# Kernel tuning notes

Measured on AMD Instinct MI355X. Metric: run time of the kernel, lower is better.

## Reference

```python
import math
import jax
import jax.numpy as jnp
from jax import lax
import numpy as np

D_MODEL = 1024
BATCH = 32
SEQ = 2048
DEPTH = 2

CHUNK = 64
Q_BLOCK = 128
ROPE_THETA = 10000.0
NORM_EPS = 1e-6

DA_HEADS = 4
DA_QK_DIM = 64
DA_V_DIM = 2 * DA_QK_DIM
DA_WIDTH = DA_HEADS * DA_V_DIM

HG_HEADS = 4
HG_DIM = 128
HG_WIDTH = HG_HEADS * HG_DIM

RW_HEADS = 8
RW_DIM = 64
RW_WIDTH = RW_HEADS * RW_DIM
RW_DECAY_LORA = 64
RW_A_LORA = 64
RW_V_LORA = 32
RW_GATE_LORA = 128
RW_GN_EPS = 64e-5
RW_COLS = (RW_WIDTH, RW_WIDTH, RW_WIDTH, RW_DECAY_LORA, RW_A_LORA, RW_GATE_LORA)
RW_SHIFT_WIDTH = sum(RW_COLS)
RW_SPLIT_IDX = tuple(np.cumsum(RW_COLS)[:-1].tolist())

N_BRANCHES = 3
FFN_HIDDEN = -(-8 * D_MODEL // (3 * 256)) * 256
ADA_WIDTH = 6 * D_MODEL

COL_SIZES = (
    2 * DA_HEADS * DA_QK_DIM, 2 * DA_HEADS * DA_QK_DIM, DA_WIDTH,
    HG_WIDTH, HG_WIDTH, HG_WIDTH, HG_WIDTH,
    RW_SHIFT_WIDTH,
    N_BRANCHES * D_MODEL,
)
IN_COLS = sum(COL_SIZES)
SPLIT_IDX = tuple(np.cumsum(COL_SIZES)[:-1].tolist())


def rms_norm(x, w, eps=NORM_EPS):
    xf = x.astype(jnp.float32)
    y = xf * lax.rsqrt(jnp.mean(xf * xf, axis=-1, keepdims=True) + eps)
    return (y * w.astype(jnp.float32)).astype(x.dtype)


def rope_tables(positions):
    inv_freq = ROPE_THETA ** (-jnp.arange(0, DA_QK_DIM, 2, dtype=jnp.float32) / DA_QK_DIM)
    ang = positions.astype(jnp.float32)[..., None] * inv_freq
    return jnp.cos(ang), jnp.sin(ang)


def apply_rope(x, cos, sin):
    cos = cos[:, :, None, None, :]
    sin = sin[:, :, None, None, :]
    x1, x2 = jnp.split(x, 2, axis=-1)
    return jnp.concatenate([x1 * cos - x2 * sin, x2 * cos + x1 * sin], axis=-1)


def diff_attention(q, k, v, cos, sin, lam_vecs, subln_w, layer_idx):
    Bn, Sn = q.shape[0], q.shape[1]
    q = apply_rope(q.reshape(Bn, Sn, DA_HEADS, 2, DA_QK_DIM).astype(jnp.float32), cos, sin) * (DA_QK_DIM ** -0.5)
    k = apply_rope(k.reshape(Bn, Sn, DA_HEADS, 2, DA_QK_DIM).astype(jnp.float32), cos, sin)
    v = v.reshape(Bn, Sn, DA_HEADS, DA_V_DIM).astype(jnp.float32)
    lam_init = 0.8 - 0.6 * math.exp(-0.3 * layer_idx)
    lv = lam_vecs.astype(jnp.float32)
    lam = jnp.exp(jnp.sum(lv[0] * lv[1])) - jnp.exp(jnp.sum(lv[2] * lv[3])) + lam_init
    outs = []
    for blk in range(Sn // Q_BLOCK):
        start = blk * Q_BLOCK
        end = start + Q_BLOCK
        s = jnp.einsum('bqhme,bkhme->bhmqk', q[:, start:end], k[:, :end])
        q_chunk = (start + jnp.arange(Q_BLOCK)) // CHUNK
        k_chunk = jnp.arange(end) // CHUNK
        allowed = k_chunk[None, :] <= q_chunk[:, None]
        p = jax.nn.softmax(jnp.where(allowed, s, -jnp.inf), axis=-1)
        pd = p[:, :, 0] - lam * p[:, :, 1]
        outs.append(jnp.einsum('bhqk,bkhd->bqhd', pd, v[:, :end]))
    o = jnp.concatenate(outs, axis=1)
    o = rms_norm(o, subln_w) * (1.0 - lam_init)
    return o.reshape(Bn, Sn, DA_WIDTH)


def hgrn2(f_pre, i_in, q_in, g_in, lb, norm_w):
    Bn, Sn = f_pre.shape[0], f_pre.shape[1]
    nc = Sn // CHUNK
    z = f_pre.astype(jnp.float32)
    lb = lb.astype(jnp.float32)
    log_f = jnp.logaddexp(jnp.log(lb), jnp.log1p(-lb) + jax.nn.log_sigmoid(z))
    key = (1.0 - lb) * jax.nn.sigmoid(-z)

    def to_chunks(t):
        return t.astype(jnp.float32).reshape(Bn, nc, CHUNK, HG_HEADS, HG_DIM).transpose(1, 0, 3, 2, 4)

    causal = jnp.tril(jnp.ones((CHUNK, CHUNK), dtype=bool))

    def chunk_step(state, inp):
        qc, kc, vc, lfc = inp
        b = jnp.cumsum(lfc, axis=2)
        rel = jnp.where(causal[:, :, None], b[:, :, :, None, :] - b[:, :, None, :, :], -jnp.inf)
        scores = jnp.einsum('bhqd,bhkd,bhqkd->bhqk', qc, kc, jnp.exp(rel))
        o_intra = jnp.einsum('bhqk,bhkv->bhqv', scores, vc)
        o_inter = jnp.einsum('bhqd,bhdv->bhqv', qc * jnp.exp(b), state)
        b_last = b[:, :, -1:, :]
        new_state = jnp.exp(b_last)[:, :, 0, :, None] * state + jnp.einsum(
            'bhkd,bhkv->bhdv', kc * jnp.exp(b_last - b), vc)
        return new_state, o_intra + o_inter

    s0 = jnp.zeros((Bn, HG_HEADS, HG_DIM, HG_DIM), jnp.float32)
    _, o = lax.scan(chunk_step, s0, (to_chunks(q_in), to_chunks(key), to_chunks(i_in), to_chunks(log_f)))
    o = o.transpose(1, 0, 3, 2, 4).reshape(Bn, Sn, HG_HEADS, HG_DIM)
    g = jax.nn.silu(g_in.astype(jnp.float32)).reshape(Bn, Sn, HG_HEADS, HG_DIM)
    return (rms_norm(o, norm_w) * g).reshape(Bn, Sn, HG_WIDTH)


def rwkv7(u, mu, w0, w2, a0, a2, g2, k_k, k_a, r_k, gn_w, gn_b, v_first, v_res):
    Bn, Sn = u.shape[0], u.shape[1]
    u = u.astype(jnp.float32)
    u_prev = jnp.pad(u, ((0, 0), (1, 0), (0, 0)))[:, :-1]
    u = u + (u_prev - u) * mu
    r, k, v, w_lo, a_lo, g_lo = jnp.split(u, RW_SPLIT_IDX, axis=-1)
    w = -jax.nn.softplus(-(w0 + jnp.tanh(w_lo) @ w2)) - 0.5
    decay = jnp.exp(-jnp.exp(w))
    a = jax.nn.sigmoid(a0 + a_lo @ a2)
    g = jax.nn.sigmoid(g_lo) @ g2
    if v_res is None:
        v_first = v
    else:
        v0, v1, v2 = v_res
        v = v + (v_first - v) * jax.nn.sigmoid(v0 + (v @ v1) @ v2)

    def heads(t):
        return t.reshape(Bn, Sn, RW_HEADS, RW_DIM)

    kk = heads(k * k_k)
    kk = kk * lax.rsqrt(jnp.maximum(jnp.sum(kk * kk, axis=-1, keepdims=True), 1e-24))
    k = k * (1.0 + (a - 1.0) * k_a)
    r_h, k_h, v_h, w_h, a_h = heads(r), heads(k), heads(v), heads(decay), heads(a)

    def step(state, inp):
        r_t, w_t, k_t, v_t, kk_t, a_t = inp
        sa = jnp.einsum('bhvk,bhk->bhv', state, -kk_t)
        state = (state * w_t[:, :, None, :] + sa[..., None] * (kk_t * a_t)[:, :, None, :]
                 + v_t[..., None] * k_t[:, :, None, :])
        return state, jnp.einsum('bhvk,bhk->bhv', state, r_t)

    s0 = jnp.zeros((Bn, RW_HEADS, RW_DIM, RW_DIM), jnp.float32)
    xs = tuple(t.transpose(1, 0, 2, 3) for t in (r_h, w_h, k_h, v_h, kk, a_h))
    _, o = lax.scan(step, s0, xs)
    o = o.transpose(1, 0, 2, 3)
    mean = jnp.mean(o, axis=-1, keepdims=True)
    var = jnp.mean(jnp.square(o - mean), axis=-1, keepdims=True)
    o = (o - mean) * lax.rsqrt(var + RW_GN_EPS) * gn_w.reshape(RW_HEADS, RW_DIM) + gn_b.reshape(RW_HEADS, RW_DIM)
    o = o + jnp.sum(r_h * k_h * r_k, axis=-1, keepdims=True) * v_h
    return o.reshape(Bn, Sn, RW_WIDTH) * g, v_first


def setup_inputs(seed: int = 0) -> dict:
    key = jax.random.key(seed)
    keys = jax.random.split(key, 40)
    counter = [0]

    def nk():
        counter[0] += 1
        return keys[counter[0] - 1]

    def normal(shape, scale):
        return jax.random.normal(nk(), shape, jnp.float32) * scale

    L, D = DEPTH, D_MODEL
    x = normal((BATCH, SEQ, D), 1.0)
    c = normal((BATCH, D), 1.0)
    offset = jax.random.randint(nk(), (BATCH, 1), 0, 1024, dtype=jnp.int32)
    positions = offset + jnp.arange(SEQ, dtype=jnp.int32)[None, :]
    return {
        "x": x,
        "c": c,
        "positions": positions,
        "ada_w": normal((L, D, ADA_WIDTH), 0.5 * D ** -0.5),
        "ada_b": normal((L, ADA_WIDTH), 0.01),
        "norm_mix_w": 1.0 + normal((L, D), 0.05),
        "norm_ffn_w": 1.0 + normal((L, D), 0.05),
        "w_in": normal((L, D, IN_COLS), D ** -0.5),
        "da_lambda": normal((L, 4, DA_QK_DIM), 0.1),
        "da_subln_w": 1.0 + normal((L, DA_V_DIM), 0.05),
        "hg_lb": normal((L, HG_WIDTH), 0.5),
        "hg_norm_w": 1.0 + normal((L, HG_DIM), 0.05),
        "rw_mu": jax.random.uniform(nk(), (L, RW_SHIFT_WIDTH), jnp.float32, 0.0, 1.0),
        "rw_w0": jax.random.uniform(nk(), (L, RW_WIDTH), jnp.float32, -6.0, -1.0),
        "rw_w2": normal((L, RW_DECAY_LORA, RW_WIDTH), RW_DECAY_LORA ** -0.5),
        "rw_a0": normal((L, RW_WIDTH), 0.1),
        "rw_a2": normal((L, RW_A_LORA, RW_WIDTH), RW_A_LORA ** -0.5),
        "rw_g2": normal((L, RW_GATE_LORA, RW_WIDTH), RW_GATE_LORA ** -0.5),
        "rw_k_k": 0.85 + normal((L, RW_WIDTH), 0.05),
        "rw_k_a": 1.0 + normal((L, RW_WIDTH), 0.05),
        "rw_r_k": normal((L, RW_HEADS, RW_DIM), 0.1),
        "rw_gn_w": 1.0 + normal((L, RW_WIDTH), 0.05),
        "rw_gn_b": normal((L, RW_WIDTH), 0.01),
        "rw_v0": normal((L - 1, RW_WIDTH), 0.1),
        "rw_v1": normal((L - 1, RW_WIDTH, RW_V_LORA), RW_WIDTH ** -0.5),
        "rw_v2": normal((L - 1, RW_V_LORA, RW_WIDTH), RW_V_LORA ** -0.5),
        "w_branch_a": normal((L, DA_WIDTH, D), DA_WIDTH ** -0.5),
        "w_branch_b": normal((L, HG_WIDTH, D), HG_WIDTH ** -0.5),
        "w_branch_c": normal((L, RW_WIDTH, D), RW_WIDTH ** -0.5),
        "w_out": normal((L, D, D), D ** -0.5),
        "ffn_w_in": normal((L, D, 2 * FFN_HIDDEN), D ** -0.5),
        "ffn_w_out": normal((L, FFN_HIDDEN, D), FFN_HIDDEN ** -0.5),
        "final_norm_w": 1.0 + normal((D,), 0.05),
    }


def reference(x, c, positions, ada_w, ada_b, norm_mix_w, norm_ffn_w, w_in, da_lambda, da_subln_w,
              hg_lb, hg_norm_w, rw_mu, rw_w0, rw_w2, rw_a0, rw_a2, rw_g2, rw_k_k, rw_k_a, rw_r_k,
              rw_gn_w, rw_gn_b, rw_v0, rw_v1, rw_v2, w_branch_a, w_branch_b, w_branch_c, w_out,
              ffn_w_in, ffn_w_out, final_norm_w):
    dt = x.dtype
    cos, sin = rope_tables(positions)
    lb_all = jnp.cumsum(jax.nn.softmax(hg_lb.astype(jnp.float32), axis=0), axis=0)
    lb_all = lb_all - lb_all[0]
    c_act = jax.nn.silu(c.astype(jnp.float32))
    v_first = None
    for l in range(DEPTH):
        ada = c_act @ ada_w[l].astype(jnp.float32) + ada_b[l].astype(jnp.float32)
        shift1, scale1, gate1, shift2, scale2, gate2 = [t[:, None, :] for t in jnp.split(ada, 6, axis=-1)]

        h = rms_norm(x, norm_mix_w[l]).astype(jnp.float32) * (1.0 + scale1) + shift1
        u = h.astype(dt) @ w_in[l]
        da_q, da_k, da_v, hg_f, hg_i, hg_q, hg_g, rw_u, gates = jnp.split(u, SPLIT_IDX, axis=-1)
        o_a = diff_attention(da_q, da_k, da_v, cos, sin, da_lambda[l], da_subln_w[l], l)
        o_b = hgrn2(hg_f, hg_i, hg_q, hg_g, lb_all[l], hg_norm_w[l])
        v_res = None if l == 0 else (rw_v0[l - 1], rw_v1[l - 1], rw_v2[l - 1])
        o_c, v_first = rwkv7(rw_u, rw_mu[l], rw_w0[l], rw_w2[l], rw_a0[l], rw_a2[l], rw_g2[l],
                             rw_k_k[l], rw_k_a[l], rw_r_k[l], rw_gn_w[l], rw_gn_b[l], v_first, v_res)
        g_a, g_b, g_c = jnp.split(jax.nn.sigmoid(gates.astype(jnp.float32)), N_BRANCHES, axis=-1)
        merged = g_a * (o_a @ w_branch_a[l]) + g_b * (o_b @ w_branch_b[l]) + g_c * (o_c @ w_branch_c[l])
        mix = merged.astype(dt) @ w_out[l]
        x = x + (gate1 * mix).astype(dt)

# ... rest of the reference not shown
```

## Files before the change

kernel.hip:

```cpp
#include <hip/hip_runtime.h>
#include <hip/hip_cooperative_groups.h>
#include <stdint.h>
#include <cstdio>
namespace cg = cooperative_groups;

typedef unsigned short bf16_t;
typedef short bf16x8 __attribute__((ext_vector_type(8)));
typedef float f32x4 __attribute__((ext_vector_type(4)));
typedef float f32x2 __attribute__((ext_vector_type(2)));
#define DEV __device__ __forceinline__
#define PHASE __device__ __forceinline__

#ifndef SINGLE_LAUNCH
#define SINGLE_LAUNCH 1
#endif

constexpr int T_TOK = 65536, DM = 1024, SEQ = 2048, US = 4864, ADAW = 6144, FFH = 2816;
constexpr size_t WIN = 0, WBA = 8650752, WBB = 9175040, WBC = 9699328, WOUT = 10223616, WFI = 11272192,
                 WFO = 17039360, WLAYER = 19922944;
constexpr int SMEM_BYTES = 80896;
constexpr int NPHASE = 20;

struct Params {
  const float* x; const float* c; const int* pos;
// ... 12 lines not shown
DEV float hi16(unsigned v) { return __uint_as_float(v & 0xFFFF0000u); }
#define UNPACK8(v, f) { f[0]=lo16(v.x); f[1]=hi16(v.x); f[2]=lo16(v.y); f[3]=hi16(v.y); f[4]=lo16(v.z); f[5]=hi16(v.z); f[6]=lo16(v.w); f[7]=hi16(v.w); }
#define PACK8(f) make_uint4(pack2(f[0],f[1]), pack2(f[2],f[3]), pack2(f[4],f[5]), pack2(f[6],f[7]))
template <int CTRL> DEV float dpp(float x) { return __int_as_float(__builtin_amdgcn_update_dpp(0, __float_as_int(x), CTRL, 0xF, 0xF, true)); }
DEV float red8_sum(float x) { x += dpp<0xB1>(x); x += dpp<0x4E>(x); x += dpp<0x141>(x); return x; }
DEV float red16_sum(float x) { x = red8_sum(x); x += dpp<0x140>(x); return x; }
DEV float red16_max(float x) { x = fmaxf(x, dpp<0xB1>(x)); x = fmaxf(x, dpp<0x4E>(x)); x = fmaxf(x, dpp<0x141>(x)); x = fmaxf(x, dpp<0x140>(x)); return x; }
DEV float wave_sum(float x) {
#pragma unroll
  for (int o = 32; o >= 1; o >>= 1) x += __shfl_xor(x, o, 64);
  return x;
}
DEV int opaque_tid() { int t = threadIdx.x; asm volatile("" : "+v"(t)); return t; }
DEV bf16x8 as_frag(uint4 v) { union { uint4 u; bf16x8 b; } c; c.u = v; return c.b; }
#define MFMA(a, b, c) __builtin_amdgcn_mfma_f32_16x16x32_bf16(a, b, c, 0, 0, 0)

template <int NT>
DEV void gemm_tile(const int tid, const bf16_t* A, int lda, const bf16_t* B, int ldb, int K, char* smem,
                   f32x4 (&acc)[4][NT]) {
  constexpr int BN = NT * 32;
  constexpr int LS = 64;
  bf16_t* As = (bf16_t*)smem;
  bf16_t* Bs = As + 2 * 128 * LS;
  const int lane = tid & 63, wave = tid >> 6, wr = wave >> 1, wc = wave & 1;
  const int fr = lane & 15, fq = lane >> 4;
  constexpr int NB = BN * 8 / 256;
#pragma unroll
  for (int m = 0; m < 4; ++m)
#pragma unroll
    for (int n = 0; n < NT; ++n) acc[m][n] = (f32x4){0.f, 0.f, 0.f, 0.f};
  const int nk = K >> 6;
  const int lrow = tid >> 3, lcc = tid & 7;
  const bf16_t* Ap = A + (size_t)lrow * lda + ((lcc ^ (lrow & 7)) * 8);
  const bf16_t* Bp = B + (size_t)lrow * ldb + ((lcc ^ (lrow & 7)) * 8);
  const size_t a32 = (size_t)32 * lda, b32 = (size_t)32 * ldb;
  const int rofs0 = (fq ^ (fr & 7)) * 8, rofs1 = rofs0 ^ 32;
#define GT_DMA(buf, koff)                                                                                    \
  {                                                                                                          \
    bf16_t* Ad = As + (buf) * 128 * LS + tid * 8;                                                            \
    bf16_t* Bd = Bs + (buf) * BN * LS + tid * 8;                                                             \
    _Pragma("unroll") for (int i = 0; i < 4; ++i)                                                            \
      __builtin_amdgcn_global_load_lds((const unsigned*)(Ap + i * a32 + (koff)), (unsigned*)(Ad + i * 32 * LS), 16, 0, 0); \
    _Pragma("unroll") for (int i = 0; i < NB; ++i)                                                           \
      __builtin_amdgcn_global_load_lds((const unsigned*)(Bp + i * b32 + (koff)), (unsigned*)(Bd + i * 32 * LS), 16, 0, 0); \
  }
  GT_DMA(0, 0)
  asm volatile("s_waitcnt vmcnt(0)" ::: "memory");
  __syncthreads();
  for (int kt = 0; kt < nk; ++kt) {
    const int buf = kt & 1;
    if (kt + 1 < nk) GT_DMA(buf ^ 1, (kt + 1) * 64)
    const bf16_t* Ab = As + buf * 128 * LS + (wr * 64 + fr) * LS;
    const bf16_t* Bb = Bs + buf * BN * LS + (wc * (NT * 16) + fr) * LS;
#pragma unroll
    for (int ks = 0; ks < 2; ++ks) {
      const int ro = ks ? rofs1 : rofs0;
      bf16x8 af[4], bfr[NT];
#pragma unroll
      for (int m = 0; m < 4; ++m) af[m] = *(const bf16x8*)(Ab + m * 16 * LS + ro);
#pragma unroll
      for (int n = 0; n < NT; ++n) bfr[n] = *(const bf16x8*)(Bb + n * 16 * LS + ro);
#pragma unroll
      for (int m = 0; m < 4; ++m)
#pragma unroll
        for (int n = 0; n < NT; ++n) acc[m][n] = MFMA(af[m], bfr[n], acc[m][n]);
    }
    asm volatile("s_waitcnt vmcnt(0)" ::: "memory");
    __syncthreads();
  }
#undef GT_DMA
}

template <int NT>
DEV void stage_acc(const int tid, float* Cs, const f32x4 (&acc)[4][NT]) {
  constexpr int LDC = NT * 32 + 4;
  const int lane = tid & 63, wave = tid >> 6, wr = wave >> 1, wc = wave & 1, fr = lane & 15, fq = lane >> 4;
#pragma unroll
  for (int m = 0; m < 4; ++m)
#pragma unroll
    for (int n = 0; n < NT; ++n)
#pragma unroll
      for (int j = 0; j < 4; ++j) Cs[(wr * 64 + m * 16 + fq * 4 + j) * LDC + wc * (NT * 16) + n * 16 + fr] = acc[m][n][j];
}

DEV bool tile_for(int it, int nM, int nN, int& tm, int& tn) {
  const int nx = gridDim.x >> 3;
  const int xcd = blockIdx.x & 7, local = blockIdx.x >> 3;
  const long id = ((long)it * 8 + xcd) * nx + local;
  if (local >= nx || id >= (long)nM * nN) return false;
  const int per_group = 8 * nN;
  const int g = (int)(id / per_group), r = (int)(id % per_group);
  tn = r >> 3; tm = g * 8 + (r & 7);
  return true;
}

PHASE void phase_prep(const Params& p, char* smem) {
  const int tid = opaque_tid();
  if (blockIdx.x == 0 && tid < 8) p.counters[tid] = 0u;
  if (blockIdx.x == 0) for (int i = tid; i < 3456; i += 256) p.counters[256 + i] = 0u;
  float* tile = (float*)smem;
  const int NCONV = 2 * 4864, NADA = 192;
  for (int item0 = blockIdx.x; item0 < NCONV + NADA; item0 += gridDim.x) {
    const int item = (item0 < NADA) ? (NCONV + item0) : (item0 - NADA);
    if (item < NCONV) {
      const int l = item / 4864; int r = item % 4864;
      const float* src; int K, Nsrc, nT, perm = 0; size_t dst;
      if (r < 2112) { src = p.w_in + (size_t)l * 1024 * 8448; K = 1024; Nsrc = 8448; dst = WIN; nT = 132; }
      else if (r < 2240) { r -= 2112; src = p.w_br_a + (size_t)l * 512 * 1024; K = 512; Nsrc = 1024; dst = WBA; nT = 16; }
      else if (r < 2368) { r -= 2240; src = p.w_br_b + (size_t)l * 512 * 1024; K = 512; Nsrc = 1024; dst = WBB; nT = 16; }
      else if (r < 2496) { r -= 2368; src = p.w_br_c + (size_t)l * 512 * 1024; K = 512; Nsrc = 1024; dst = WBC; nT = 16; }
      else if (r < 2752) { r -= 2496; src = p.w_out + (size_t)l * 1024 * 1024; K = 1024; Nsrc = 1024; dst = WOUT; nT = 16; }
      else if (r < 4160) { r -= 2752; src = p.ffn_w_in + (size_t)l * 1024 * 5632; K = 1024; Nsrc = 5632; dst = WFI; nT = 88; perm = 1; }
      else { r -= 4160; src = p.ffn_w_out + (size_t)l * 2816 * 1024; K = 2816; Nsrc = 1024; dst = WFO; nT = 16; }
      const int kt = r / nT, nt = r % nT;
      const int colbase = perm ? ((nt & 1) * FFH + 64 * (nt >> 1)) : nt * 64;
      __syncthreads();
#pragma unroll
      for (int i = 0; i < 16; ++i) {
        const int k = i * 4 + (tid >> 6), j = tid & 63;
        tile[k * 65 + j] = src[(size_t)(kt * 64 + k) * Nsrc + colbase + j];
      }
      __syncthreads();
      const int row = tid >> 2, kc = (tid & 3) * 16;
      float f[16];
#pragma unroll
      for (int i = 0; i < 16; ++i) f[i] = tile[(kc + i) * 65 + row];
      bf16_t* d = p.wt + (size_t)l * WLAYER + dst + (size_t)(nt * 64 + row) * K + kt * 64 + kc;
      *(uint4*)d = make_uint4(pack2(f[0], f[1]), pack2(f[2], f[3]), pack2(f[4], f[5]), pack2(f[6], f[7]));
      *(uint4*)(d + 8) = make_uint4(pack2(f[8], f[9]), pack2(f[10], f[11]), pack2(f[12], f[13]), pack2(f[14], f[15]));
    } else {
      const int a = item - NCONV;
      const int l = a / 96, r = a % 96, ntile = r >> 2, bg = r & 3;
      float* cact = (float*)smem;
      __syncthreads();
      for (int i = tid; i < 8 * 1024; i += 256) {
        const float cv = p.c[(size_t)(bg * 8 + (i >> 10)) * DM + (i & 1023)];
        cact[i] = cv * sigm(cv);
      }
      __syncthreads();
      const int n = ntile * 256 + tid;
      const float* W = p.ada_w + (size_t)l * DM * ADAW + n;
      float acc[8];
#pragma unroll
      for (int b = 0; b < 8; ++b) acc[b] = 0.f;
      for (int k0 = 0; k0 < DM; k0 += 16) {
        float w[16];
#pragma unroll
        for (int kk = 0; kk < 16; ++kk) w[kk] = W[(size_t)(k0 + kk) * ADAW];
#pragma unroll
        for (int kk = 0; kk < 16; ++kk)
#pragma unroll
          for (int b = 0; b < 8; ++b) acc[b] += cact[b * 1024 + k0 + kk] * w[kk];
      }
      const float bias = p.ada_b[l * ADAW + n];
#pragma unroll
      for (int b = 0; b < 8; ++b) p.ada[((size_t)l * 32 + bg * 8 + b) * ADAW + n] = acc[b] + bias;
    }
  }
}

PHASE void phase_norm(const float* __restrict__ x, const float* __restrict__ w, const float* __restrict__ ada_l,
                    int shift_off, int scale_off, bf16_t* __restrict__ h) {
  const int tid = opaque_tid();
  const int lane = tid & 63, wave = tid >> 6;
  for (int row = blockIdx.x * 4 + wave; row < T_TOK; row += gridDim.x * 4) {
    const float* xr = x + (size_t)row * DM;
    float4 v[4]; float ss = 0.f;
#pragma unroll
    for (int i = 0; i < 4; ++i) { v[i] = *(const float4*)(xr + i * 256 + lane * 4); ss += v[i].x * v[i].x + v[i].y * v[i].y + v[i].z * v[i].z + v[i].w * v[i].w; }
    ss = wave_sum(ss);
    const float rstd = rsqrtf(ss * (1.f / DM) + 1e-6f);
    const float* ad = ada_l + (size_t)(row / SEQ) * ADAW;
#pragma unroll
    for (int i = 0; i < 4; ++i) {
      const int col = i * 256 + lane * 4;
      const float4 ww = *(const float4*)(w + col), sc = *(const float4*)(ad + scale_off + col), sh = *(const float4*)(ad + shift_off + col);
      const float o0 = v[i].x * rstd * ww.x * (1.f + sc.x) + sh.x, o1 = v[i].y * rstd * ww.y * (1.f + sc.y) + sh.y;
      const float o2 = v[i].z * rstd * ww.z * (1.f + sc.z) + sh.z, o3 = v[i].w * rstd * ww.w * (1.f + sc.w) + sh.w;
      *(uint2*)(h + (size_t)row * DM + col) = make_uint2(pack2(o0, o1), pack2(o2, o3));
    }
  }
}

PHASE void phase_final(float* __restrict__ x, const float* __restrict__ w) {
  const int tid = opaque_tid();
  const int lane = tid & 63, wave = tid >> 6;
  for (int row = blockIdx.x * 4 + wave; row < T_TOK; row += gridDim.x * 4) {
    float* xr = x + (size_t)row * DM;
    float4 v[4]; float ss = 0.f;
#pragma unroll
    for (int i = 0; i < 4; ++i) { v[i] = *(const float4*)(xr + i * 256 + lane * 4); ss += v[i].x * v[i].x + v[i].y * v[i].y + v[i].z * v[i].z + v[i].w * v[i].w; }
    ss = wave_sum(ss);
    const float rstd = rsqrtf(ss * (1.f / DM) + 1e-6f);
#pragma unroll
    for (int i = 0; i < 4; ++i) {
      const int col = i * 256 + lane * 4;
      const float4 ww = *(const float4*)(w + col);
      *(float4*)(xr + col) = make_float4(v[i].x * rstd * ww.x, v[i].y * rstd * ww.y, v[i].z * rstd * ww.z, v[i].w * rstd * ww.w);
    }
  }
}

PHASE void phase_gemm_in(const Params& p, int l, char* smem) {
  const bf16_t* Wt = p.wt + (size_t)l * WLAYER + WIN;
  float* Cs = (float*)smem;
  const int tid = opaque_tid();
  for (int it = 0;; ++it) {
    int tm, tn;
    if (!tile_for(it, 512, 42, tm, tn)) break;
    f32x4 acc[4][4];
    gemm_tile<4>(tid, p.h + (size_t)tm * 128 * DM, DM, Wt + (size_t)tn * 128 * DM, DM, DM, smem, acc);
    stage_acc<4>(tid, Cs, acc);
    __syncthreads();
    const size_t row0 = (size_t)tm * 128;
    if (tn < 8) {
      const float qs = (tn < 4) ? 0.125f : 1.f;
      const int ch = tid & 15, g = ch >> 3, cc = ch & 7;
      if (cc < 4) {
#pragma unroll 1
        for (int i = 0; i < 8; ++i) {
          const int r = (tid >> 4) + i * 16;
          const float pos = (float)p.pos[row0 + r];
          const float* c1 = Cs + r * 132 + g * 64 + cc * 8;
          float o1[8], o2[8];
#pragma unroll
          for (int e = 0; e < 8; ++e) {
            const float x1 = c1[e], x2 = c1[32 + e];
            const float inv = exp2f(-(float)(cc * 8 + e) * 0.41524101186092029f);
            float rev = pos * inv * 0.15915494309189535f;
            rev -= rintf(rev);
            const float s = __builtin_amdgcn_sinf(rev), c = __builtin_amdgcn_cosf(rev);
            o1[e] = (x1 * c - x2 * s) * qs; o2[e] = (x2 * c + x1 * s) * qs;
          }
          bf16_t* d = p.u + (row0 + r) * US + tn * 128 + g * 64 + cc * 8;
          *(uint4*)d = PACK8(o1);
          *(uint4*)(d + 32) = PACK8(o2);
        }
      }
    } else if (tn < 12) {
      const int b = (int)(row0 / SEQ), s0 = (int)(row0 % SEQ), vc0 = (tn - 8) * 128;
      const int rch = tid & 15;
#pragma unroll 1
      for (int i = 0; i < 8; ++i) {
        const int c = (tid >> 4) + i * 16;
        float f[8];
#pragma unroll
        for (int j = 0; j < 8; ++j) f[j] = Cs[(rch * 8 + j) * 132 + c];
        *(uint4*)(p.vT + ((size_t)b * 512 + vc0 + c) * SEQ + s0 + rch * 8) = PACK8(f);
      }
    } else {
      const int ch = tid & 15;
#pragma unroll 1
      for (int i = 0; i < 8; ++i) {
        const int r = (tid >> 4) + i * 16;
        const float4 a = *(const float4*)(Cs + r * 132 + ch * 8), b = *(const float4*)(Cs + r * 132 + ch * 8 + 4);
        *(uint4*)(p.u + (row0 + r) * US + tn * 128 - 512 + ch * 8) = make_uint4(pack2(a.x, a.y), pack2(a.z, a.w), pack2(b.x, b.y), pack2(b.z, b.w));
      }
    }
    __syncthreads();
  }
}

PHASE void phase_vlo(const Params& p, int l, char* smem) {
  float* vs = (float*)smem;
  const int tid = opaque_tid();
  const float* mu = p.rw_mu + (size_t)l * 1792 + 1024;
  const float* v1 = p.rw_v1;
  for (int item = blockIdx.x; item < T_TOK / 32; item += gridDim.x) {
    const size_t tok0 = (size_t)item * 32;
    __syncthreads();
#pragma unroll 1
    for (int i = 0; i < 8; ++i) {
      const int c = tid + i * 256;
      const int t = c >> 6, cc = c & 63;
      const size_t tok = tok0 + t;
      const uint4 cur = *(const uint4*)(p.u + tok * US + 3072 + 1024 + cc * 8);
      uint4 prv = make_uint4(0, 0, 0, 0);
      if ((tok % SEQ) != 0) prv = *(const uint4*)(p.u + (tok - 1) * US + 3072 + 1024 + cc * 8);
      float a[8], b[8];
      UNPACK8(cur, a); UNPACK8(prv, b);
#pragma unroll
      for (int e = 0; e < 8; ++e) vs[t * 512 + cc * 8 + e] = a[e] + (b[e] - a[e]) * mu[cc * 8 + e];
    }
    __syncthreads();
    const int j = tid & 31, tg = tid >> 5;
    float acc[4] = {0.f, 0.f, 0.f, 0.f};
    for (int k0 = 0; k0 < 512; k0 += 16) {
      float w[16];
#pragma unroll
      for (int kk = 0; kk < 16; ++kk) w[kk] = v1[(k0 + kk) * 32 + j];
#pragma unroll
      for (int kk = 0; kk < 16; ++kk)
#pragma unroll
        for (int i = 0; i < 4; ++i) acc[i] += vs[(tg * 4 + i) * 512 + k0 + kk] * w[kk];
    }
#pragma unroll
    for (int i = 0; i < 4; ++i) p.vlo[(tok0 + tg * 4 + i) * 32 + j] = acc[i];
  }
}

PHASE void att_item(const Params& p, int l, int item, char* smem) {
  const int qc = 31 - (item >> 7);
  const int bh = item & 127, b = bh >> 2, h = bh & 3;
  const int tid = opaque_tid(), lane = tid & 63, wave = tid >> 6, fr = lane & 15, fq = lane >> 4;
  const int m = wave >> 1, rh = wave & 1;
  bf16_t* Ks = (bf16_t*)smem;
  bf16_t* Vt = Ks + 2 * 64 * 72;
  bf16_t* Ps = Vt + 128 * 72;
  float* Ox = (float*)smem;
  const size_t tok0 = (size_t)b * SEQ + (size_t)qc * 64;
  const float* lv = p.da_lambda + (size_t)l * 256;
  float d1 = 0.f, d2 = 0.f;
  for (int i = 0; i < 64; ++i) { d1 += lv[i] * lv[64 + i]; d2 += lv[128 + i] * lv[192 + i]; }
  const float lam_init = 0.8f - 0.6f * __expf(-0.3f * (float)l);
  const float lam = __expf(d1) - __expf(d2) + lam_init;

  bf16x8 qf[2][2];
#pragma unroll
  for (int mt = 0; mt < 2; ++mt)
#pragma unroll
    for (int ks = 0; ks < 2; ++ks)
      qf[mt][ks] = *(const bf16x8*)(p.u + (tok0 + rh * 32 + mt * 16 + fr) * US + h * 128 + m * 64 + ks * 32 + fq * 8);
  f32x4 o[2][8];
  float mx[2][4], ls[2][4];
#pragma unroll
  for (int mt = 0; mt < 2; ++mt) {
#pragma unroll
    for (int n = 0; n < 8; ++n) o[mt][n] = (f32x4){0.f, 0.f, 0.f, 0.f};
#pragma unroll
    for (int j = 0; j < 4; ++j) { mx[mt][j] = -1e30f; ls[mt][j] = 0.f; }
  }
  bf16_t* Pw = Ps + wave * 32 * 72;
  for (int kt = 0; kt <= qc; ++kt) {
    __syncthreads();
#pragma unroll
    for (int i = 0; i < 4; ++i) {
      const int c = tid + i * 256;
      const int mm = c >> 9, key = (c >> 3) & 63, cc = c & 7;
      *(uint4*)(Ks + (mm * 64 + key) * 72 + cc * 8) =
          *(const uint4*)(p.u + ((size_t)b * SEQ + kt * 64 + key) * US + 512 + h * 128 + mm * 64 + cc * 8);
    }
#pragma unroll
// ... 497 lines not shown

PHASE void phase_mix(const Params& p, int l, char* smem) {
  int* sitem = (int*)(smem + SMEM_BYTES - 16);
  const int tid0 = opaque_tid();
  while (true) {
    __syncthreads();
    if (tid0 == 0) *sitem = (int)atomicAdd(p.counters + l * 4 + 0, 1u);
    __syncthreads();
    const int item = *sitem;
    if (item >= 256) break;
    rwkv_item(p, l, item, smem);
  }
  while (true) {
    __syncthreads();
    if (tid0 == 0) *sitem = (int)atomicAdd(p.counters + l * 4 + 1, 1u);
    __syncthreads();
    const int item = *sitem;
    if (item >= 128) break;
    hgrn_item(p, l, item, smem);
  }
  while (true) {
    __syncthreads();
    if (tid0 == 0) *sitem = (int)atomicAdd(p.counters + l * 4 + 2, 1u);
    __syncthreads();
    const int item = *sitem;
    if (item >= 4096) break;
    att_item(p, l, item, smem);
  }
}

PHASE void phase_merge(const Params& p, int l, char* smem) {
  const bf16_t* Wl = p.wt + (size_t)l * WLAYER;
  float* Cs = (float*)smem;
  const int tid = opaque_tid();
  for (int it = 0;; ++it) {
    int tm, tn;
    if (!tile_for(it, 512, 16, tm, tn)) break;
    const size_t row0 = (size_t)tm * 128;
    f32x4 acc[4][2], G[4][2], M[4][2];
#pragma unroll
    for (int m = 0; m < 4; ++m)
#pragma unroll
      for (int n = 0; n < 2; ++n) M[m][n] = (f32x4){0.f, 0.f, 0.f, 0.f};
#pragma unroll 1
    for (int br = 0; br < 3; ++br) {
      gemm_tile<2>(tid, p.h + row0 * DM, DM, Wl + WIN + (size_t)(5376 + br * 1024 + tn * 64) * DM, DM, DM, smem, acc);
#pragma unroll
      for (int m = 0; m < 4; ++m)
#pragma unroll
        for (int n = 0; n < 2; ++n)
#pragma unroll
          for (int j = 0; j < 4; ++j) G[m][n][j] = sigm(acc[m][n][j]);
      const int aoff = (br == 0) ? 0 : (br == 1 ? 2560 : 3072);
      const size_t woff = (br == 0) ? WBA : (br == 1 ? WBB : WBC);
      gemm_tile<2>(tid, p.u + row0 * US + aoff, US, Wl + woff + (size_t)(tn * 64) * 512, 512, 512, smem, acc);
#pragma unroll
      for (int m = 0; m < 4; ++m)
#pragma unroll
        for (int n = 0; n < 2; ++n)
#pragma unroll
          for (int j = 0; j < 4; ++j) M[m][n][j] += G[m][n][j] * acc[m][n][j];
    }
    stage_acc<2>(tid, Cs, M);
    __syncthreads();
    {
      const int ch = tid & 7;
#pragma unroll 1
      for (int i = 0; i < 4; ++i) {
        const int r = (tid >> 3) + i * 32;
        const float4 a = *(const float4*)(Cs + r * 68 + ch * 8), b = *(const float4*)(Cs + r * 68 + ch * 8 + 4);
        *(uint4*)(p.u + (row0 + r) * US + 1024 + tn * 64 + ch * 8) = make_uint4(pack2(a.x, a.y), pack2(a.z, a.w), pack2(b.x, b.y), pack2(b.z, b.w));
      }
    }
    __syncthreads();
  }
}

PHASE void phase_gemm_res(const bf16_t* A, int lda, const bf16_t* Wt, int K, const float* xin, float* xout,
                        const float* ada_l, int gate_off, char* smem) {
  float* Cs = (float*)smem;
  const int tid = opaque_tid();
  for (int it = 0;; ++it) {
    int tm, tn;
    if (!tile_for(it, 512, 8, tm, tn)) break;
    const size_t row0 = (size_t)tm * 128;
    f32x4 acc[4][4];
    gemm_tile<4>(tid, A + row0 * lda, lda, Wt + (size_t)(tn * 128) * K, K, K, smem, acc);
    stage_acc<4>(tid, Cs, acc);
    __syncthreads();
    const float* gate = ada_l + (size_t)(row0 / SEQ) * ADAW + gate_off + tn * 128;
    const int c4 = (tid & 31) * 4;
    const float4 gv = *(const float4*)(gate + c4);
#pragma unroll 1
    for (int i = 0; i < 16; ++i) {
      const int r = (tid >> 5) + i * 8;
      const float4 cv = *(const float4*)(Cs + r * 132 + c4);
      const size_t off = (row0 + r) * DM + tn * 128 + c4;
      const float4 xv = *(const float4*)(xin + off);
      *(float4*)(xout + off) = make_float4(xv.x + gv.x * cv.x, xv.y + gv.y * cv.y, xv.z + gv.z * cv.z, xv.w + gv.w * cv.w);
    }
    __syncthreads();
  }
}

PHASE void phase_ffn_in(const Params& p, int l, char* smem) {
  const bf16_t* Wt = p.wt + (size_t)l * WLAYER + WFI;
  float* Cs = (float*)smem;
  const int tid = opaque_tid();
  for (int it = 0;; ++it) {
    int tm, tn;
    if (!tile_for(it, 512, 44, tm, tn)) break;
    const size_t row0 = (size_t)tm * 128;
    f32x4 acc[4][4];
    gemm_tile<4>(tid, p.h + row0 * DM, DM, Wt + (size_t)(tn * 128) * DM, DM, DM, smem, acc);
    stage_acc<4>(tid, Cs, acc);
    __syncthreads();
    const int ch = tid & 7;
#pragma unroll 1
    for (int i = 0; i < 4; ++i) {
      const int r = (tid >> 3) + i * 32;
      const float* cp = Cs + r * 132 + ch * 8;
      float o[8];
#pragma unroll
      for (int e = 0; e < 8; ++e) { const float g = cp[e], uu = cp[64 + e]; o[e] = g * sigm(g) * uu; }
      *(uint4*)(p.u + (row0 + r) * FFH + tn * 64 + ch * 8) = PACK8(o);
    }
    __syncthreads();
  }
}

#define XB_TMO      128
#define XB_XCNT(j)  (256  + 64 * (j))
#define XB_XSUB(j)  (1280 + 64 * (j))
#define XB_XGEN(j)  (2304 + 64 * (j))
#define XB_TOP      3328
#define XB_TOPGEN   3392
#define XCD_BAR_WORDS 3456
#define XB_SPIN_CAP (1u << 18)
#define LAS __attribute__((address_space(3)))
DEV unsigned xb_ld(unsigned* p) { return __hip_atomic_load(p, __ATOMIC_RELAXED, __HIP_MEMORY_SCOPE_AGENT); }
DEV unsigned xb_add(unsigned* p, unsigned v) { return __hip_atomic_fetch_add(p, v, __ATOMIC_RELAXED, __HIP_MEMORY_SCOPE_AGENT); }
DEV unsigned xb_xcc_id() { return (unsigned)__builtin_amdgcn_s_getreg((3 << 11) | 20) & 0xFu; }
#define XB_SPIN(cond, bar) do { unsigned _sp = 0; while (cond) { __builtin_amdgcn_s_sleep(1); \
    if ((++_sp & 255u) == 0u) { if (xb_ld(&(bar)[XB_TMO])) break; if (_sp > XB_SPIN_CAP) { atomicAdd(&(bar)[XB_TMO], 1u); break; } } } } while (0)
struct XcdBarrier { unsigned* bar; unsigned x; volatile LAS unsigned* st; };
DEV XcdBarrier xcd_barrier_post(unsigned* bar, volatile LAS unsigned* st) {
  XcdBarrier b; b.bar = bar; b.x = xb_xcc_id(); b.st = st;
  if (threadIdx.x == 0) (void)xb_add(&bar[XB_XCNT(b.x)], 1u);
  return b;
}
DEV void xcd_barrier_complete(unsigned* bar, unsigned x, unsigned& nloc, unsigned& nx) {
  const unsigned G = gridDim.x * gridDim.y * gridDim.z;
  unsigned sum, cnt, mine, sp = 0u;
  for (;;) {
    sum = 0u; cnt = 0u; mine = 0u;
#pragma unroll
    for (unsigned j = 0; j < 16; ++j) { const unsigned c = xb_ld(&bar[XB_XCNT(j)]); sum += c; cnt += (c > 0u) ? 1u : 0u; mine = (j == x) ? c : mine; }
    if (sum == G) break;
    __builtin_amdgcn_s_sleep(1);
    if ((++sp & 255u) == 0u) { if (xb_ld(&bar[XB_TMO])) break; if (sp > XB_SPIN_CAP) { atomicAdd(&bar[XB_TMO], 1u); break; } }
  }
  nloc = mine > 0u ? mine : 1u; nx = cnt > 0u ? cnt : 1u;
}
DEV void xcd_barrier(const XcdBarrier& b) {
  asm volatile("s_waitcnt vmcnt(0)" ::: "memory");
  __syncthreads();
  if (threadIdx.x == 0) {
    unsigned* bar = b.bar;
    __builtin_amdgcn_s_waitcnt(0);
    unsigned nloc = b.st[0], nx = b.st[1];
    if (nloc == 0u) { xcd_barrier_complete(bar, b.x, nloc, nx); b.st[0] = nloc; b.st[1] = nx; }
    const unsigned old = xb_add(&bar[XB_XSUB(b.x)], 1u);
    const unsigned gen = old / nloc;
    if (old + 1u == (gen + 1u) * nloc) {
      __builtin_amdgcn_fence(__ATOMIC_RELEASE, "agent");
      asm volatile("s_waitcnt vmcnt(0)" ::: "memory");
      const unsigned og = xb_add(&bar[XB_TOP], 1u);
      const unsigned tg = og / nx;
      if (og + 1u == (tg + 1u) * nx) xb_add(&bar[XB_TOPGEN], 1u);
      else XB_SPIN(xb_ld(&bar[XB_TOPGEN]) == tg, bar);
      __builtin_amdgcn_fence(__ATOMIC_ACQUIRE, "agent");
      xb_add(&bar[XB_XGEN(b.x)], 1u);
      asm volatile("s_waitcnt vmcnt(0)" ::: "memory");
    } else {
      XB_SPIN(xb_ld(&bar[XB_XGEN(b.x)]) == gen, bar);
      __builtin_amdgcn_fence(__ATOMIC_ACQUIRE, "agent");
      asm volatile("s_waitcnt vmcnt(0)" ::: "memory");
    }
  }
  __syncthreads();
}

__global__ void __launch_bounds__(256, 2) mega(Params p_in, int ph_lo, int ph_hi) {
  extern __shared__ __attribute__((aligned(16))) char smem[];
  cg::grid_group grid = cg::this_grid();
  const Params& p = p_in;
  bool first = true;
#define RUN(ph) if ((ph) >= ph_lo && (ph) < ph_hi)
  unsigned epoch = 0;
  __shared__ unsigned xb_words[4];
  if (threadIdx.x < 4) xb_words[threadIdx.x] = 0u;
  __syncthreads();
  XcdBarrier xb;
  xb.bar = p.counters + 256; xb.x = 0u; xb.st = (volatile LAS unsigned*)xb_words;
#define SYNC { if (!first) { ++epoch; if (epoch == 1) { grid.sync(); xb = xcd_barrier_post(p.counters + 256, (volatile LAS unsigned*)xb_words); } else xcd_barrier(xb); } first = false; }
  RUN(0) { SYNC; phase_prep(p, smem); }
#pragma unroll 1
  for (int l = 0; l < 2; ++l) {
    const int base = 1 + 9 * l;
    const float* ada_l = p.ada + (size_t)l * 32 * ADAW;
// ... 67 lines not shown
```

Baseline: 12.16 ms.

## Use 256x128 GEMM tiles for input, residual and FFN-in projections

```diff
diff --git a/kernel.hip b/kernel.hip
--- a/kernel.hip
+++ b/kernel.hip
@@ -118,6 +118,81 @@
 #pragma unroll
       for (int j = 0; j < 4; ++j) Cs[(wr * 64 + m * 16 + fq * 4 + j) * LDC + wc * (NT * 16) + n * 16 + fr] = acc[m][n][j];
 }
+
+DEV void gemm_tile256(const int tid, const bf16_t* A, int lda, const bf16_t* B, int ldb, int K, char* smem,
+                      f32x4 (&acc)[8][4]) {
+  bf16_t* As = (bf16_t*)smem;
+  bf16_t* Bs = As + 3 * 8192;
+  const int lane = tid & 63, wave = tid >> 6, wr = wave >> 1, wc = wave & 1;
+  const int fr = lane & 15, fq = lane >> 4;
+#pragma unroll
+  for (int m = 0; m < 8; ++m)
+#pragma unroll
+    for (int n = 0; n < 4; ++n) acc[m][n] = (f32x4){0.f, 0.f, 0.f, 0.f};
+  const int nk = K >> 5;
+  const int drow = tid >> 2, dphys = tid & 3, dg = (0 - (tid >> 4)) & 3;
+  const bf16_t* Ap = A + (size_t)drow * lda + ((dphys ^ dg) * 8);
+  const bf16_t* Bp = B + (size_t)drow * ldb + ((dphys ^ dg) * 8);
+  const size_t a64 = (size_t)64 * lda, b64 = (size_t)64 * ldb;
+  const int rofs = (fq ^ ((0 - (fr >> 2)) & 3)) * 8;
+#define G2_DMA(st, kk)                                                                                        \
+  {                                                                                                           \
+    bf16_t* Ad = As + (st) * 8192 + tid * 8;                                                                  \
+    bf16_t* Bd = Bs + (st) * 4096 + tid * 8;                                                                  \
+    _Pragma("unroll") for (int i = 0; i < 4; ++i)                                                             \
+      __builtin_amdgcn_global_load_lds((const unsigned*)(Ap + i * a64 + (kk) * 32), (unsigned*)(Ad + i * 2048), 16, 0, 0); \
+    _Pragma("unroll") for (int i = 0; i < 2; ++i)                                                             \
+      __builtin_amdgcn_global_load_lds((const unsigned*)(Bp + i * b64 + (kk) * 32), (unsigned*)(Bd + i * 2048), 16, 0, 0); \
+  }
+  G2_DMA(0, 0)
+  G2_DMA(1, 1)
+  int st = 0;
+  for (int kt = 0; kt < nk; ++kt) {
+    if (kt + 1 < nk) asm volatile("s_waitcnt vmcnt(6)" ::: "memory");
+    else asm volatile("s_waitcnt vmcnt(0)" ::: "memory");
+    __builtin_amdgcn_s_barrier();
+    asm volatile("" ::: "memory");
+    const int s2 = (st >= 1) ? st - 1 : 2;
+    const bool pf = (kt + 2 < nk);
+    bf16_t* Ad = As + s2 * 8192 + tid * 8;
+    bf16_t* Bd = Bs + s2 * 4096 + tid * 8;
+    const bf16_t* Asrc = Ap + (kt + 2) * 32;
+    const bf16_t* Bsrc = Bp + (kt + 2) * 32;
+    const bf16_t* Ab = As + st * 8192 + (wr * 128 + fr) * 32 + rofs;
+    const bf16_t* Bb = Bs + st * 4096 + (wc * 64 + fr) * 32 + rofs;
+    bf16x8 bfr[4], af[4];
+#pragma unroll
+    for (int n = 0; n < 4; ++n) bfr[n] = *(const bf16x8*)(Bb + n * 512);
+#pragma unroll
+    for (int m = 0; m < 4; ++m) af[m] = *(const bf16x8*)(Ab + m * 512);
+#pragma unroll
+    for (int m = 0; m < 8; ++m) {
+#pragma unroll
+      for (int n = 0; n < 4; ++n) acc[m][n] = MFMA(af[m & 3], bfr[n], acc[m][n]);
+      if (m + 4 < 8) af[m & 3] = *(const bf16x8*)(Ab + (m + 4) * 512);
+      if (pf) {
+        if (m < 4) __builtin_amdgcn_global_load_lds((const unsigned*)(Asrc + m * a64), (unsigned*)(Ad + m * 2048), 16, 0, 0);
+        else if (m < 6) __builtin_amdgcn_global_load_lds((const unsigned*)(Bsrc + (m - 4) * b64), (unsigned*)(Bd + (m - 4) * 2048), 16, 0, 0);
+      }
+      __builtin_amdgcn_sched_barrier(0);
+    }
+    st = (st == 2) ? 0 : st + 1;
+  }
+#undef G2_DMA
+  __syncthreads();
+}
+
+template <int PS>
+DEV void stage_half(const int tid, float* Cs, const f32x4 (&acc)[8][4]) {
+  const int lane = tid & 63, wave = tid >> 6, wr = wave >> 1, wc = wave & 1, fr = lane & 15, fq = lane >> 4;
+#pragma unroll
+  for (int m = 0; m < 4; ++m)
+#pragma unroll
+    for (int n = 0; n < 4; ++n)
+#pragma unroll
+      for (int j = 0; j < 4; ++j) Cs[(wr * 64 + m * 16 + fq * 4 + j) * 132 + wc * 64 + n * 16 + fr] = acc[PS * 4 + m][n][j];
+}
+#define RMAP(r, ps) ((((r) >> 6) << 7) + (ps) * 64 + ((r) & 63))
 
 DEV bool tile_for(int it, int nM, int nN, int& tm, int& tn) {
   const int nx = gridDim.x >> 3;
@@ -243,57 +318,61 @@
   const int tid = opaque_tid();
   for (int it = 0;; ++it) {
     int tm, tn;
-    if (!tile_for(it, 512, 42, tm, tn)) break;
-    f32x4 acc[4][4];
-    gemm_tile<4>(tid, p.h + (size_t)tm * 128 * DM, DM, Wt + (size_t)tn * 128 * DM, DM, DM, smem, acc);
-    stage_acc<4>(tid, Cs, acc);
-    __syncthreads();
-    const size_t row0 = (size_t)tm * 128;
-    if (tn < 8) {
-      const float qs = (tn < 4) ? 0.125f : 1.f;
-      const int ch = tid & 15, g = ch >> 3, cc = ch & 7;
-      if (cc < 4) {
+    if (!tile_for(it, 256, 42, tm, tn)) break;
+    f32x4 acc[8][4];
+    gemm_tile256(tid, p.h + (size_t)tm * 256 * DM, DM, Wt + (size_t)tn * 128 * DM, DM, DM, smem, acc);
+    const size_t row0 = (size_t)tm * 256;
+#pragma unroll
+    for (int ps = 0; ps < 2; ++ps) {
+      if (ps == 0) stage_half<0>(tid, Cs, acc); else stage_half<1>(tid, Cs, acc);
+      __syncthreads();
+      if (tn < 8) {
+        const float qs = (tn < 4) ? 0.125f : 1.f;
+        const int ch = tid & 15, g = ch >> 3, cc = ch & 7;
+        if (cc < 4) {
+#pragma unroll 1
+          for (int i = 0; i < 8; ++i) {
+            const int r = (tid >> 4) + i * 16;
+            const size_t grow = row0 + RMAP(r, ps);
+            const float pos = (float)p.pos[grow];
+            const float* c1 = Cs + r * 132 + g * 64 + cc * 8;
+            float o1[8], o2[8];
+#pragma unroll
+            for (int e = 0; e < 8; ++e) {
+              const float x1 = c1[e], x2 = c1[32 + e];
+              const float inv = exp2f(-(float)(cc * 8 + e) * 0.41524101186092029f);
+              float rev = pos * inv * 0.15915494309189535f;
+              rev -= rintf(rev);
+              const float sn = __builtin_amdgcn_sinf(rev), cs = __builtin_amdgcn_cosf(rev);
+              o1[e] = (x1 * cs - x2 * sn) * qs; o2[e] = (x2 * cs + x1 * sn) * qs;
+            }
+            bf16_t* d = p.u + grow * US + tn * 128 + g * 64 + cc * 8;
+            *(uint4*)d = PACK8(o1);
+            *(uint4*)(d + 32) = PACK8(o2);
+          }
+        }
+      } else if (tn < 12) {
+        const int b = (int)(row0 / SEQ), s0 = (int)(row0 % SEQ), vc0 = (tn - 8) * 128;
+        const int rch = tid & 15;
+#pragma unroll 1
+        for (int i = 0; i < 8; ++i) {
+          const int c = (tid >> 4) + i * 16;
+          float f[8];
+#pragma unroll
+          for (int j = 0; j < 8; ++j) f[j] = Cs[(rch * 8 + j) * 132 + c];
+          *(uint4*)(p.vT + ((size_t)b * 512 + vc0 + c) * SEQ + s0 + RMAP(rch * 8, ps)) = PACK8(f);
+        }
+      } else {
+        const int ch = tid & 15;
 #pragma unroll 1
         for (int i = 0; i < 8; ++i) {
           const int r = (tid >> 4) + i * 16;
-          const float pos = (float)p.pos[row0 + r];
-          const float* c1 = Cs + r * 132 + g * 64 + cc * 8;
-          float o1[8], o2[8];
-#pragma unroll
-          for (int e = 0; e < 8; ++e) {
-            const float x1 = c1[e], x2 = c1[32 + e];
-            const float inv = exp2f(-(float)(cc * 8 + e) * 0.41524101186092029f);
-            float rev = pos * inv * 0.15915494309189535f;
-            rev -= rintf(rev);
-            const float s = __builtin_amdgcn_sinf(rev), c = __builtin_amdgcn_cosf(rev);
-            o1[e] = (x1 * c - x2 * s) * qs; o2[e] = (x2 * c + x1 * s) * qs;
-          }
-          bf16_t* d = p.u + (row0 + r) * US + tn * 128 + g * 64 + cc * 8;
-          *(uint4*)d = PACK8(o1);
-          *(uint4*)(d + 32) = PACK8(o2);
+          const float4 a = *(const float4*)(Cs + r * 132 + ch * 8), b = *(const float4*)(Cs + r * 132 + ch * 8 + 4);
+          *(uint4*)(p.u + (row0 + RMAP(r, ps)) * US + tn * 128 - 512 + ch * 8) = make_uint4(pack2(a.x, a.y), pack2(a.z, a.w), pack2(b.x, b.y), pack2(b.z, b.w));
         }
       }
-    } else if (tn < 12) {
-      const int b = (int)(row0 / SEQ), s0 = (int)(row0 % SEQ), vc0 = (tn - 8) * 128;
-      const int rch = tid & 15;
-#pragma unroll 1
-      for (int i = 0; i < 8; ++i) {
-        const int c = (tid >> 4) + i * 16;
-        float f[8];
-#pragma unroll
-        for (int j = 0; j < 8; ++j) f[j] = Cs[(rch * 8 + j) * 132 + c];
-        *(uint4*)(p.vT + ((size_t)b * 512 + vc0 + c) * SEQ + s0 + rch * 8) = PACK8(f);
-      }
-    } else {
-      const int ch = tid & 15;
-#pragma unroll 1
-      for (int i = 0; i < 8; ++i) {
-        const int r = (tid >> 4) + i * 16;
-        const float4 a = *(const float4*)(Cs + r * 132 + ch * 8), b = *(const float4*)(Cs + r * 132 + ch * 8 + 4);
-        *(uint4*)(p.u + (row0 + r) * US + tn * 128 - 512 + ch * 8) = make_uint4(pack2(a.x, a.y), pack2(a.z, a.w), pack2(b.x, b.y), pack2(b.z, b.w));
-      }
-    }
-    __syncthreads();
+      __syncthreads();
+    }
   }
 }
 
@@ -957,24 +1036,27 @@
   const int tid = opaque_tid();
   for (int it = 0;; ++it) {
     int tm, tn;
-    if (!tile_for(it, 512, 8, tm, tn)) break;
-    const size_t row0 = (size_t)tm * 128;
-    f32x4 acc[4][4];
-    gemm_tile<4>(tid, A + row0 * lda, lda, Wt + (size_t)(tn * 128) * K, K, K, smem, acc);
-    stage_acc<4>(tid, Cs, acc);
-    __syncthreads();
+    if (!tile_for(it, 256, 8, tm, tn)) break;
+    const size_t row0 = (size_t)tm * 256;
+    f32x4 acc[8][4];
+    gemm_tile256(tid, A + row0 * lda, lda, Wt + (size_t)(tn * 128) * K, K, K, smem, acc);
     const float* gate = ada_l + (size_t)(row0 / SEQ) * ADAW + gate_off + tn * 128;
     const int c4 = (tid & 31) * 4;
     const float4 gv = *(const float4*)(gate + c4);
+#pragma unroll
+    for (int ps = 0; ps < 2; ++ps) {
+      if (ps == 0) stage_half<0>(tid, Cs, acc); else stage_half<1>(tid, Cs, acc);
+      __syncthreads();
 #pragma unroll 1
-    for (int i = 0; i < 16; ++i) {
-      const int r = (tid >> 5) + i * 8;
-      const float4 cv = *(const float4*)(Cs + r * 132 + c4);
-      const size_t off = (row0 + r) * DM + tn * 128 + c4;
-      const float4 xv = *(const float4*)(xin + off);
-      *(float4*)(xout + off) = make_float4(xv.x + gv.x * cv.x, xv.y + gv.y * cv.y, xv.z + gv.z * cv.z, xv.w + gv.w * cv.w);
-    }
-    __syncthreads();
+      for (int i = 0; i < 16; ++i) {
+        const int r = (tid >> 5) + i * 8;
+        const float4 cv = *(const float4*)(Cs + r * 132 + c4);
+        const size_t off = (row0 + RMAP(r, ps)) * DM + tn * 128 + c4;
+        const float4 xv = *(const float4*)(xin + off);
+        *(float4*)(xout + off) = make_float4(xv.x + gv.x * cv.x, xv.y + gv.y * cv.y, xv.z + gv.z * cv.z, xv.w + gv.w * cv.w);
+      }
+      __syncthreads();
+    }
   }
 }
 
@@ -984,23 +1066,26 @@
   const int tid = opaque_tid();
   for (int it = 0;; ++it) {
     int tm, tn;
-    if (!tile_for(it, 512, 44, tm, tn)) break;
-    const size_t row0 = (size_t)tm * 128;
-    f32x4 acc[4][4];
-    gemm_tile<4>(tid, p.h + row0 * DM, DM, Wt + (size_t)(tn * 128) * DM, DM, DM, smem, acc);
-    stage_acc<4>(tid, Cs, acc);
-    __syncthreads();
+    if (!tile_for(it, 256, 44, tm, tn)) break;
+    const size_t row0 = (size_t)tm * 256;
+    f32x4 acc[8][4];
+    gemm_tile256(tid, p.h + row0 * DM, DM, Wt + (size_t)(tn * 128) * DM, DM, DM, smem, acc);
     const int ch = tid & 7;
+#pragma unroll
+    for (int ps = 0; ps < 2; ++ps) {
+      if (ps == 0) stage_half<0>(tid, Cs, acc); else stage_half<1>(tid, Cs, acc);
+      __syncthreads();
 #pragma unroll 1
-    for (int i = 0; i < 4; ++i) {
-      const int r = (tid >> 3) + i * 32;
-      const float* cp = Cs + r * 132 + ch * 8;
-      float o[8];
-#pragma unroll
-      for (int e = 0; e < 8; ++e) { const float g = cp[e], uu = cp[64 + e]; o[e] = g * sigm(g) * uu; }
-      *(uint4*)(p.u + (row0 + r) * FFH + tn * 64 + ch * 8) = PACK8(o);
-    }
-    __syncthreads();
+      for (int i = 0; i < 4; ++i) {
+        const int r = (tid >> 3) + i * 32;
+        const float* cp = Cs + r * 132 + ch * 8;
+        float o[8];
+#pragma unroll
+        for (int e = 0; e < 8; ++e) { const float g = cp[e], uu = cp[64 + e]; o[e] = g * sigm(g) * uu; }
+        *(uint4*)(p.u + (row0 + RMAP(r, ps)) * FFH + tn * 64 + ch * 8) = PACK8(o);
+      }
+      __syncthreads();
+    }
   }
 }
 
```

Result: faster. 11.89 ms (-2.3%).
